# Performance work log

Measured on AMD Instinct MI355X. Metric: run time of the kernel, lower is better.

Reference implementation:

```python
import math
import jax
import jax.numpy as jnp
from jax import lax
import numpy as np

D_MODEL = 1024
BATCH = 8
SEQ = 4096
DEPTH = 2

CTX_LEN = 256
GRID_W = 64
ROPE_BASE = 10000.0
F32 = jnp.float32
NEG_INF = -1e30
LN_EPS = 1e-6

HY_W = 256
HY_ORDER = 2
HY_DIRS = 2
HY_EMB = 33
HY_FFN = 64
HY_MIN_DECAY = math.log(1e-2) / 1.5
HY_MAX_DECAY = math.log(1e-2) / 0.3

SWA_HEADS = 4
SWA_KV = 2
SWA_HD = 64
SWA_WIN = 128
SWA_BLOCK = 128

RW_HEADS = 4
RW_HD = 64
RW_W = RW_HEADS * RW_HD
RW_DECAY_R = 64
RW_AAA_R = 64
RW_GATE_R = 128
RW_GN_EPS = 64e-5

DF_HEADS = 4
DF_HD = 32
DF_VD = 2 * DF_HD
DF_W = DF_HEADS * DF_VD
DF_BLOCK = 128

N_BRANCH = 4
BR_W = 256
D_FF = 2816
DN_ALPHA = (2 * DEPTH) ** 0.25
DN_BETA = (8 * DEPTH) ** -0.25

SWA_SIZES = (SWA_HEADS * SWA_HD, SWA_KV * SWA_HD, SWA_KV * SWA_HD)
RW_SIZES = (RW_W, RW_W, RW_W, RW_DECAY_R, RW_DECAY_R, RW_AAA_R, RW_GATE_R, RW_GATE_R)
DF_SIZES = (DF_W, DF_W, DF_W)
IN_SIZES = (3 * HY_W, sum(SWA_SIZES), sum(RW_SIZES), sum(DF_SIZES), N_BRANCH * D_MODEL)
IN_COLS = sum(IN_SIZES)


def split_at(t, sizes):
    return jnp.split(t, np.cumsum(sizes)[:-1].tolist(), axis=-1)


def layer_norm(x, g=None, b=None):
    xf = x.astype(F32)
    mu = jnp.mean(xf, -1, keepdims=True)
    var = jnp.mean(jnp.square(xf - mu), -1, keepdims=True)
    y = (xf - mu) * lax.rsqrt(var + LN_EPS)
    if g is not None:
        y = y * g + b
    return y.astype(x.dtype)


def modulate(x, shift, scale):
    return layer_norm(x) * (1 + scale) + shift


def dwconv3(x, w, b):
    xp = jnp.pad(x, ((0, 0), (1, 1), (0, 0)))
    return xp[:, :-2] * w[0] + x * w[1] + xp[:, 2:] * w[2] + b


def axial_rope(x):
    L, d = x.shape[1], x.shape[-1]
    rows = L // GRID_W
    row = jnp.repeat(jnp.arange(rows), GRID_W)
    col = jnp.tile(jnp.arange(GRID_W), rows)
    nf = d // 4
    inv = ROPE_BASE ** (-jnp.arange(nf, dtype=F32) / nf)
    bshape = (L,) + (1,) * (x.ndim - 3) + (nf,)
    xf = x.astype(F32)
    out = []
    for half, pos in enumerate((row, col)):
        ang = (pos.astype(F32)[:, None] * inv[None, :]).reshape(bshape)
        cos, sin = jnp.cos(ang), jnp.sin(ang)
        xh = xf[..., half * 2 * nf:(half + 1) * 2 * nf]
        x1, x2 = xh[..., :nf], xh[..., nf:]
        out += [x1 * cos - x2 * sin, x1 * sin + x2 * cos]
    return jnp.concatenate(out, -1).astype(x.dtype)


def sink_softmax(logit_list, sink_b):
    lead = logit_list[0].shape[:-1]
    z = jnp.concatenate([t.astype(F32) for t in logit_list]
                        + [jnp.broadcast_to(sink_b.astype(F32), lead + (1,))], -1)
    return jax.nn.softmax(z, -1)[..., :-1]


def hyena_spectrum(L, w1, b1, w2, b2, w3, freq):
    t = jnp.linspace(0.0, 1.0, L, dtype=F32)[:, None]
    bands = (HY_EMB - 1) // 2
    w = 2.0 * math.pi * jnp.arange(L, dtype=F32) / L
    fb = jnp.linspace(1e-4, bands - 1, bands, dtype=F32)
    ang = w[:, None] * fb[None, :]
    z = jnp.concatenate([t, jnp.cos(ang), -jnp.sin(ang)], -1)
    fr = freq.astype(F32)
    hdn = jnp.sin(fr * (z @ w1.astype(F32) + b1.astype(F32)))
    hdn = jnp.sin(fr * (hdn @ w2.astype(F32) + b2.astype(F32)))
    filt = (hdn @ w3.astype(F32)).reshape(L, HY_ORDER, HY_DIRS, HY_W)
    deltas = jnp.abs(jnp.linspace(HY_MIN_DECAY, HY_MAX_DECAY, HY_W, dtype=F32))
    filt = filt * jnp.exp(-t * deltas[None, :])[:, None, None, :]
    filt = filt / jnp.sum(jnp.abs(filt), axis=(0, 2), keepdims=True)
    fwd, bwd = filt[:, :, 0], filt[:, :, 1]
    kern = jnp.concatenate([fwd, jnp.zeros_like(fwd[:1]), bwd[:0:-1]], axis=0)
    return jnp.fft.rfft(kern, axis=0)


def fft_longconv(z, kf, bias):
    L = z.shape[1]
    zf = jnp.fft.rfft(z.astype(F32), n=2 * L, axis=1)
    y = jnp.fft.irfft(zf * kf[None], n=2 * L, axis=1)[:, :L]
    return (y + z * bias).astype(z.dtype)


def hyena_mix(p, conv_w, conv_b, kf, bias):
    v, x1, x2 = jnp.split(dwconv3(p, conv_w, conv_b), 3, -1)
    zz = x1 * fft_longconv(v, kf[:, 0], bias[0])
    return x2 * fft_longconv(zz, kf[:, 1], bias[1])


def hyena_branch(p, pc, need_ctx, conv_w, conv_b, fw1, fb1, fw2, fb2, fw3, ffreq, bias):
    kf = hyena_spectrum(p.shape[1], fw1, fb1, fw2, fb2, fw3, ffreq)
    y = hyena_mix(p, conv_w, conv_b, kf, bias)
    yc = None
    if need_ctx:
        kfc = hyena_spectrum(pc.shape[1], fw1, fb1, fw2, fb2, fw3, ffreq)
        yc = hyena_mix(pc, conv_w, conv_b, kfc, bias)
    return y, yc


def swa_latent(q, k, v, kc, vc, sink):
    B, L = q.shape[:2]
    nb = L // SWA_BLOCK
    G = SWA_HEADS // SWA_KV
    scale = SWA_HD ** -0.5
    qb = q.reshape(B, nb, SWA_BLOCK, SWA_KV, G, SWA_HD)

    def band(t):
        tp = jnp.pad(t, ((0, 0), (SWA_BLOCK, SWA_BLOCK), (0, 0), (0, 0)))
        tp = tp.reshape(B, nb + 2, SWA_BLOCK, SWA_KV, SWA_HD)
        return jnp.concatenate([tp[:, :-2], tp[:, 1:-1], tp[:, 2:]], axis=2)

    kb, vb = band(k), band(v)
    s_loc = jnp.einsum('bnqkgd,bnskd->bnkgqs', qb, kb).astype(F32) * scale
    s_ctx = jnp.einsum('bnqkgd,bckd->bnkgqc', qb, kc).astype(F32) * scale
    blk = jnp.arange(nb)[:, None, None]
    qpos = blk * SWA_BLOCK + jnp.arange(SWA_BLOCK)[None, :, None]
    kpos = (blk - 1) * SWA_BLOCK + jnp.arange(3 * SWA_BLOCK)[None, None, :]
    valid = (jnp.abs(kpos - qpos) <= SWA_WIN) & (kpos >= 0) & (kpos < L)
    s_loc = jnp.where(valid[None, :, None, None], s_loc, NEG_INF)
    p = sink_softmax([s_loc, s_ctx], sink.reshape(SWA_KV, G)[:, :, None, None])
    nl = 3 * SWA_BLOCK
    o = (jnp.einsum('bnkgqs,bnskd->bnqkgd', p[..., :nl].astype(v.dtype), vb)
         + jnp.einsum('bnkgqc,bckd->bnqkgd', p[..., nl:].astype(v.dtype), vc))
    return o.reshape(B, L, SWA_HEADS * SWA_HD)


def swa_context(qc, kc, vc, sink):
    B, C = qc.shape[:2]
    G = SWA_HEADS // SWA_KV
    qg = qc.reshape(B, C, SWA_KV, G, SWA_HD)
    s = jnp.einsum('bqkgd,bckd->bkgqc', qg, kc).astype(F32) * SWA_HD ** -0.5
    p = sink_softmax([s], sink.reshape(SWA_KV, G)[:, :, None, None])
    o = jnp.einsum('bkgqc,bckd->bqkgd', p.astype(vc.dtype), vc)
    return o.reshape(B, C, SWA_HEADS * SWA_HD)


def swa_branch(p, pc, need_ctx, sink):
    B, L = p.shape[:2]
    C = pc.shape[1]
    q, k, v = split_at(p, SWA_SIZES)
    qc, kc, vc = split_at(pc, SWA_SIZES)
    q = axial_rope(q.reshape(B, L, SWA_HEADS, SWA_HD))
    k = axial_rope(k.reshape(B, L, SWA_KV, SWA_HD))
    v = v.reshape(B, L, SWA_KV, SWA_HD)
    kc = kc.reshape(B, C, SWA_KV, SWA_HD)
    vc = vc.reshape(B, C, SWA_KV, SWA_HD)
    y = swa_latent(q, k, v, kc, vc, sink)
    yc = swa_context(qc.reshape(B, C, SWA_HEADS, SWA_HD), kc, vc, sink) if need_ctx else None
    return y, yc


def rwkv_streams(p, mu, w0, w2, a0, a2, g2, k_k, k_a):
    B, L = p.shape[:2]
    pp = jnp.pad(p, ((0, 0), (1, 1), (0, 0)))
    p = p + (0.5 * (pp[:, :-2] + pp[:, 2:]) - p) * mu
    r, k, v, wd_f, wd_b, ad, gd_f, gd_b = split_at(p, RW_SIZES)

    def heads(t):
        return t.reshape(B, L, RW_HEADS, RW_HD)

    def decay(wd, w0d, w2d):
        wlog = -jax.nn.softplus(-(w0d + jnp.tanh(wd) @ w2d)) - 0.5
        return jnp.exp(-jnp.exp(wlog.astype(F32)))

    a = jax.nn.sigmoid(a0 + ad @ a2)
    kk = heads(k * k_k).astype(F32)
    kk = kk / jnp.maximum(jnp.sqrt(jnp.sum(kk * kk, -1, keepdims=True)), 1e-12)
    k = k * (1 + (a - 1) * k_a)
    g_f = jax.nn.sigmoid(gd_f) @ g2[0]
    g_b = jax.nn.sigmoid(gd_b) @ g2[1]
    return (heads(r), heads(k), heads(v), kk, heads(a),
            heads(decay(wd_f, w0[0], w2[0])), heads(decay(wd_b, w0[1], w2[1])),
            heads(g_f), heads(g_b))


def rwkv_scan(state0, r, dec, k, v, kk, a, reverse, emit):
    xs = tuple(jnp.moveaxis(t.astype(F32), 1, 0) for t in (r, dec, k, v, kk, a))

    def step(S, inp):
        r_t, w_t, k_t, v_t, kk_t, a_t = inp
        sa = jnp.einsum('bhvk,bhk->bhv', S, -kk_t)
        S = (S * w_t[:, :, None, :] + sa[..., None] * (kk_t * a_t)[:, :, None, :]
             + v_t[..., None] * k_t[:, :, None, :])
        return S, (jnp.einsum('bhvk,bhk->bhv', S, r_t) if emit else None)

    S, out = lax.scan(step, state0, xs, reverse=reverse)
    return S, (jnp.moveaxis(out, 0, 1) if emit else None)


def rwkv_out(o_f, o_b, r, k, v, g_f, g_b, r_k, lnx_g, lnx_b):
    B, L = r.shape[:2]
    gam = lnx_g.reshape(RW_HEADS, RW_HD)
    bet = lnx_b.reshape(RW_HEADS, RW_HD)

    def gn(o):
        mu = jnp.mean(o, -1, keepdims=True)
        var = jnp.mean(jnp.square(o - mu), -1, keepdims=True)
        return (o - mu) * lax.rsqrt(var + RW_GN_EPS) * gam + bet

    bonus = jnp.sum(r * k * r_k, -1, keepdims=True) * v
    y = (gn(o_f) + bonus) * g_f + (gn(o_b) + bonus) * g_b
    return y.reshape(B, L, RW_W).astype(v.dtype)


def rwkv_branch(p, pc, need_ctx, mu, w0, w2, a0, a2, g2, k_k, k_a, r_k, lnx_g, lnx_b):
    r, k, v, kk, a, d_f, d_b, g_f, g_b = rwkv_streams(p, mu, w0, w2, a0, a2, g2, k_k, k_a)
    rc, kc, vc, kkc, ac, dc_f, dc_b, gc_f, gc_b = rwkv_streams(pc, mu, w0, w2, a0, a2, g2, k_k, k_a)
    S0 = jnp.zeros((p.shape[0], RW_HEADS, RW_HD, RW_HD), F32)
    Sf, oc_f = rwkv_scan(S0, rc, dc_f, kc, vc, kkc, ac, False, need_ctx)
    Sb, oc_b = rwkv_scan(S0, rc, dc_b, kc, vc, kkc, ac, True, need_ctx)
    _, o_f = rwkv_scan(Sf, r, d_f, k, v, kk, a, False, True)
# ... rest of the reference not shown
```

## Files before the change

### kernel.hip

```cpp
#include <hip/hip_runtime.h>
#include <hip/hip_cooperative_groups.h>
#include <cstdio>
#include <cstdint>
namespace cg = cooperative_groups;

#define DI __device__ __forceinline__
typedef unsigned short bf16_t;
typedef short bf16x8 __attribute__((ext_vector_type(8)));
typedef float f32x4 __attribute__((ext_vector_type(4)));

constexpr int D = 1024, NB = 8, SL = 4096, CL = 256;
constexpr int ML = NB * SL, MC = NB * CL, MT = ML + MC;
constexpr int KEYS = SL + CL;
constexpr int NTHR = 512;
constexpr float DN_ALPHA = 1.41421356237f;
constexpr size_t UNIT = (size_t)MT * 512;

constexpr size_t WB_IN = 0;
constexpr size_t WB_GATE = WB_IN + (size_t)3328 * 1024 * 2;
constexpr size_t WB_BR = WB_GATE + (size_t)4096 * 1024 * 2;
constexpr size_t WB_OUT = WB_BR + (size_t)4 * 1024 * 256 * 2;
constexpr size_t WB_UP = WB_OUT + (size_t)1024 * 1024 * 2;
constexpr size_t WB_DOWN = WB_UP + (size_t)5632 * 1024 * 2;
constexpr size_t WB_END = WB_DOWN + (size_t)1024 * 2816 * 2;
// ... 445 lines not shown
        v = (f <= 16) ? cosf(ang) : -sinf(ang);
      }
      Z[tt * 36 + f] = v;
    }
    __syncthreads();
    for (int i = tid; i < 16 * 64; i += NTHR) {
      int tt = i >> 6, f = i & 63; float s = b1[f];
      for (int k = 0; k < 33; ++k) s += Z[tt * 36 + k] * W1[k * 64 + f];
      H1[tt * 64 + f] = sinf(fr[f] * s);
    }
    __syncthreads();
    for (int i = tid; i < 16 * 64; i += NTHR) {
      int tt = i >> 6, f = i & 63; float s = b2[f];
      for (int k = 0; k < 64; ++k) s += H1[tt * 64 + k] * W2[k * 64 + f];
      H2[tt * 64 + f] = sinf(fr[f] * s);
    }
    __syncthreads();
    float a0[16], a1[16];
#pragma unroll
    for (int i = 0; i < 16; ++i) { a0[i] = 0.f; a1[i] = 0.f; }
    for (int k = 0; k < 64; ++k) {
      float wa = w3[k * 1024 + tid], wb = w3[k * 1024 + 512 + tid];
#pragma unroll
      for (int i = 0; i < 16; ++i) { float h = H2[i * 64 + k]; a0[i] += h * wa; a1[i] += h * wb; }
    }
    {
      int w = tid & 255;
      float delta = fabsf(-3.0701134573253944f + (-15.350567286626972f + 3.0701134573253944f) * (float)w / 255.f);
#pragma unroll
      for (int i = 0; i < 16; ++i) {
        float tn = (float)(t0 + i) / (float)(Lf - 1);
        float dec = expf(-tn * delta);
        dst[(size_t)(t0 + i) * 1024 + tid] = a0[i] * dec;
        dst[(size_t)(t0 + i) * 1024 + 512 + tid] = a1[i] * dec;
      }
    }
  }
}

DI float2 cmul(float2 a, float2 b) { return make_float2(a.x * b.x - a.y * b.y, a.x * b.y + a.y * b.x); }
DI float2 cmulc(float2 a, float2 b) { return make_float2(a.x * b.x + a.y * b.y, a.y * b.x - a.x * b.y); }
DI void fft_dif(float2* X, const float2* W) {
  const int tid = my_tid();
  for (int ls = 12; ls >= 0; --ls) {
    const int span = 1 << ls;
    __syncthreads();
#pragma unroll
    for (int i = 0; i < 8; ++i) {
      int bf = tid + i * 512; int pos = bf & (span - 1); int i0 = ((bf >> ls) << (ls + 1)) + pos; int i1 = i0 + span;
      float2 a = X[i0], b = X[i1]; float2 w = W[span - 1 + pos];
      X[i0] = make_float2(a.x + b.x, a.y + b.y);
      X[i1] = cmul(make_float2(a.x - b.x, a.y - b.y), w);
    }
  }
  __syncthreads();
}
DI void fft_dit_inv(float2* X, const float2* W) {
  const int tid = my_tid();
  for (int ls = 0; ls <= 12; ++ls) {
    const int span = 1 << ls;
    __syncthreads();
#pragma unroll
    for (int i = 0; i < 8; ++i) {
      int bf = tid + i * 512; int pos = bf & (span - 1); int i0 = ((bf >> ls) << (ls + 1)) + pos; int i1 = i0 + span;
      float2 a = X[i0], b = X[i1]; float2 w = W[span - 1 + pos];
      float2 t = cmulc(b, w);
      X[i0] = make_float2(a.x + t.x, a.y + t.y);
      X[i1] = make_float2(a.x - t.x, a.y - t.y);
    }
  }
  __syncthreads();
}
DI void load_twiddles(const Params& p, float2* W) {
  const float2* tw = (const float2*)(p.ws + MISC_TW);
  for (int i = my_tid(); i < 8191; i += NTHR) {
    const int ls = 31 - __clz(i + 1); const int pos = i + 1 - (1 << ls);
    W[i] = tw[pos << (12 - ls)];
  }
}

DI void ph_kf(const Params& p, int l, char* smem) {
  float2* X = (float2*)smem; float2* W = X + 8192; float* red = (float*)(W + 8192);
  const int tid = my_tid(), lane = tid & 63, wid = tid >> 6;
  const float* rawf = (const float*)(p.ws + R_RAWF);
  float2* kf = (float2*)(p.ws + OFF_KF);
  bool tw = false;
  for (int u = blockIdx.x; u < 256; u += gridDim.x) {
    if (!tw) { load_twiddles(p, W); tw = true; }
    const int o = u >> 7, c = (u & 127) * 2;
    float2 fw[8], bw[8]; float sa = 0.f, sb = 0.f;
#pragma unroll
    for (int i = 0; i < 8; ++i) {
      int t = tid + i * 512;
      fw[i] = *(const float2*)(rawf + (size_t)t * 1024 + o * 512 + c);
      bw[i] = *(const float2*)(rawf + (size_t)t * 1024 + o * 512 + 256 + c);
      sa += fabsf(fw[i].x) + fabsf(bw[i].x); sb += fabsf(fw[i].y) + fabsf(bw[i].y);
    }
    sa = wave_sum(sa); sb = wave_sum(sb);
    __syncthreads();
    if (lane == 0) { red[wid * 2] = sa; red[wid * 2 + 1] = sb; }
    __syncthreads();
    float ta = 0.f, tb = 0.f;
#pragma unroll
    for (int w = 0; w < 8; ++w) { ta += red[w * 2]; tb += red[w * 2 + 1]; }
    const float ia = 1.f / ta, ib = 1.f / tb;
#pragma unroll
    for (int i = 0; i < 8; ++i) {
      int t = tid + i * 512;
      X[t] = make_float2(fw[i].x * ia, fw[i].y * ib);
      if (t >= 1) X[8192 - t] = make_float2(bw[i].x * ia, bw[i].y * ib);
      else X[4096] = make_float2(0.f, 0.f);
    }
    fft_dif(X, W);
    float2* ka = kf + (size_t)(o * 256 + c) * 8192; float2* kb = ka + 8192;
#pragma unroll 4
    for (int i = 0; i < 16; ++i) {
      int pidx = tid + i * 512;
      int k = (int)(__brev((unsigned)pidx) >> 19);
      int k2 = (8192 - k) & 8191;
      int p2 = (int)(__brev((unsigned)k2) >> 19);
      float2 c1 = X[pidx], c2 = X[p2];
      float2 A = make_float2(0.5f * (c1.x + c2.x), 0.5f * (c1.y - c2.y));
      float2 Bv = make_float2(0.5f * (c1.y + c2.y), -0.5f * (c1.x - c2.x));
      ka[pidx] = A; kb[pidx] = Bv;
    }
    __syncthreads();
  }
  if (l == 0) {
    const float* rawc = (const float*)(p.ws + MISC_RAWC);
    float* G = (float*)(p.ws + MISC_GCTX);
    for (int u = blockIdx.x * 8 + wid; u < 512; u += gridDim.x * 8) {
      int o = u >> 8, c = u & 255; float f[4], b[4]; float s = 0.f;
#pragma unroll
      for (int i = 0; i < 4; ++i) {
        int t = lane + i * 64;
        f[i] = rawc[(size_t)t * 1024 + o * 512 + c]; b[i] = rawc[(size_t)t * 1024 + o * 512 + 256 + c];
        s += fabsf(f[i]) + fabsf(b[i]);
      }
      s = wave_sum(s); float inv = 1.f / s;
#pragma unroll
      for (int i = 0; i < 4; ++i) {
        int t = lane + i * 64;
        G[(size_t)u * 512 + 256 + t] = f[i] * inv;
        if (t >= 1) G[(size_t)u * 512 + 256 - t] = b[i] * inv;
      }
      if (lane == 0) G[(size_t)u * 512] = 0.f;
    }
  }
}

DI void ph_ln(const float* __restrict__ src_lat, const float* __restrict__ src_ctx, float* dst_lat, float* dst_ctx,
              const float* __restrict__ ag, const float* __restrict__ ab, bf16_t* U, const float* __restrict__ mod, int sh_off, int nrows) {
  const int lane = my_tid() & 63, wid = my_tid() >> 6;
  for (int row = blockIdx.x * 8 + wid; row < nrows; row += gridDim.x * 8) {
    const float* src = row < ML ? src_lat + (size_t)row * D : src_ctx + (size_t)(row - ML) * D;
    float4 v[4];
#pragma unroll
    for (int i = 0; i < 4; ++i) v[i] = *(const float4*)(src + i * 256 + lane * 4);
    float s = 0.f;
#pragma unroll
    for (int i = 0; i < 4; ++i) s += v[i].x + v[i].y + v[i].z + v[i].w;
    float mu = wave_sum(s) * (1.f / 1024.f);
    float q = 0.f;
#pragma unroll
    for (int i = 0; i < 4; ++i) { v[i].x -= mu; v[i].y -= mu; v[i].z -= mu; v[i].w -= mu; q += v[i].x * v[i].x + v[i].y * v[i].y + v[i].z * v[i].z + v[i].w * v[i].w; }
    float rs = rsqrtf(wave_sum(q) * (1.f / 1024.f) + 1e-6f);
#pragma unroll
    for (int i = 0; i < 4; ++i) { v[i].x *= rs; v[i].y *= rs; v[i].z *= rs; v[i].w *= rs; }
    if (ag) {
      float* dst = row < ML ? dst_lat + (size_t)row * D : dst_ctx + (size_t)(row - ML) * D;
#pragma unroll
      for (int i = 0; i < 4; ++i) {
        float4 gg = *(const float4*)(ag + i * 256 + lane * 4), bb = *(const float4*)(ab + i * 256 + lane * 4);
        v[i].x = v[i].x * gg.x + bb.x; v[i].y = v[i].y * gg.y + bb.y; v[i].z = v[i].z * gg.z + bb.z; v[i].w = v[i].w * gg.w + bb.w;
        *(float4*)(dst + i * 256 + lane * 4) = v[i];
      }
      if (U) {
        s = 0.f;
#pragma unroll
        for (int i = 0; i < 4; ++i) s += v[i].x + v[i].y + v[i].z + v[i].w;
        mu = wave_sum(s) * (1.f / 1024.f); q = 0.f;
#pragma unroll
        for (int i = 0; i < 4; ++i) { v[i].x -= mu; v[i].y -= mu; v[i].z -= mu; v[i].w -= mu; q += v[i].x * v[i].x + v[i].y * v[i].y + v[i].z * v[i].z + v[i].w * v[i].w; }
        rs = rsqrtf(wave_sum(q) * (1.f / 1024.f) + 1e-6f);
#pragma unroll
        for (int i = 0; i < 4; ++i) { v[i].x *= rs; v[i].y *= rs; v[i].z *= rs; v[i].w *= rs; }
      }
    }
    if (U) {
      const float* m = mod + (size_t)mod_idx(row) * 6144 + sh_off;
#pragma unroll
      for (int i = 0; i < 4; ++i) {
        float4 sh = *(const float4*)(m + i * 256 + lane * 4), sc = *(const float4*)(m + 1024 + i * 256 + lane * 4);
        uint2 o; o.x = pack2(v[i].x * (1.f + sc.x) + sh.x, v[i].y * (1.f + sc.y) + sh.y);
        o.y = pack2(v[i].z * (1.f + sc.z) + sh.z, v[i].w * (1.f + sc.w) + sh.w);
        *(uint2*)(U + (size_t)row * D + i * 256 + lane * 4) = o;
      }
    }
  }
}

DI void ph_inproj(const Params& p, char* smem) {
  const bf16_t* U = (const bf16_t*)(p.ws + R_U);
  const bf16_t* Bt = (const bf16_t*)(p.ws + WB_IN);
  const int lane = my_tid() & 63, wid = my_tid() >> 6, wm = wid >> 2, wn = wid & 3, g = lane >> 4, r16 = lane & 15;
  for (int it = 0;; ++it) {
    int mtile, ntile;
    if (!next_tile(it, 136, 13, mtile, ntile)) break;
    f32x4 acc[8][4]; zero_acc256(acc);
    gemm_glds256(acc, U, 1024, (long)mtile * 256, Bt + (size_t)ntile * 256 * 1024, 1024, 1024, smem);
    int b, key0;
    if (mtile < 128) { b = mtile >> 4; key0 = (mtile & 15) * 256; } else { b = mtile - 128; key0 = SL; }
    const int wc0 = ntile * 256 + wn * 64;
    bf16_t* tbase = nullptr; int tcols = 0, tcol0 = 0;
    if (wc0 < 768) { tbase = (bf16_t*)(p.ws + R_PHY); tcols = 768; tcol0 = wc0; }
    else if (wc0 >= 1152 && wc0 < 1280) { tbase = (bf16_t*)(p.ws + R_VTSW); tcols = 128; tcol0 = wc0 - 1152; }
    else if (wc0 >= 1792 && wc0 < 2048) { tbase = (bf16_t*)(p.ws + R_VTDF); tcols = 256; tcol0 = wc0 - 1792; }
    if (tbase) {
#pragma unroll
      for (int mt = 0; mt < 8; ++mt)
#pragma unroll
        for (int nt = 0; nt < 4; ++nt) {
          int col = tcol0 + r16 * 4 + nt;
          int key = key0 + wm * 128 + mt * 16 + g * 4;
          uint2 o; o.x = pack2(acc[mt][nt][0], acc[mt][nt][1]); o.y = pack2(acc[mt][nt][2], acc[mt][nt][3]);
          *(uint2*)(tbase + ((size_t)b * tcols + col) * KEYS + key) = o;
        }
    } else if (wc0 < 3264) {
      bf16_t* rb; int ld, c0;
      if (wc0 < 1152) { rb = (bf16_t*)(p.ws + R_PSW); ld = 384; c0 = wc0 - 768; }
      else if (wc0 < 1792) { rb = (bf16_t*)(p.ws + R_PDF); ld = 512; c0 = wc0 - 1280; }
      else { rb = (bf16_t*)(p.ws + R_PRW); ld = 1216; c0 = wc0 - 2048; }
      const int col = c0 + r16 * 4;
#pragma unroll
      for (int mt = 0; mt < 8; ++mt)
#pragma unroll
        for (int j = 0; j < 4; ++j) {
          size_t row = (size_t)mtile * 256 + wm * 128 + mt * 16 + g * 4 + j;
          uint2 o; o.x = pack2(acc[mt][0][j], acc[mt][1][j]); o.y = pack2(acc[mt][2][j], acc[mt][3][j]);
          *(uint2*)(rb + row * ld + col) = o;
        }
    }
  }
}

DI float hy_conv3(const bf16_t* __restrict__ P, int t, int len, float w0, float w1, float w2, float bias) {
  float a = t >= 1 ? bf2f(P[t - 1]) : 0.f, b = bf2f(P[t]), c = (t + 1 < len) ? bf2f(P[t + 1]) : 0.f;
  return w0 * a + w1 * b + w2 * c + bias;
}
DI void ph_hyena(const Params& p, int l, char* smem) {
  float2* X = (float2*)smem; float2* W = X + 8192;
  const int tid = my_tid();
  const bf16_t* PT = (const bf16_t*)(p.ws + R_PHY);
  const float2* kf = (const float2*)(p.ws + OFF_KF);
  const float* cw = p.in[7] + (size_t)l * 3 * 768; const float* cb = p.in[8] + (size_t)l * 768;
  const float* hb = p.in[15] + (size_t)l * 512;
  bf16_t* Y = (bf16_t*)(p.ws + R_YHY);
  bool tw = false;
  for (int u = blockIdx.x; u < 1024; u += gridDim.x) {
    if (!tw) { load_twiddles(p, W); tw = true; }
    const int bp = u >> 8, c = u & 255; const int b0 = bp * 2, b1 = b0 + 1;
    const bf16_t* P0 = PT + ((size_t)b0 * 768) * KEYS; const bf16_t* P1 = PT + ((size_t)b1 * 768) * KEYS;
    float wv0 = cw[c], wv1 = cw[768 + c], wv2 = cw[1536 + c], bv = cb[c];
    float wa0 = cw[256 + c], wa1 = cw[768 + 256 + c], wa2 = cw[1536 + 256 + c], ba = cb[256 + c];
    float wb0 = cw[512 + c], wb1 = cw[768 + 512 + c], wb2 = cw[1536 + 512 + c], bb = cb[512 + c];
    const float bias0 = hb[c], bias1 = hb[256 + c];
    float2 vv[8];
    __syncthreads();
#pragma unroll
    for (int i = 0; i < 8; ++i) {
      int t = tid + i * 512;
      vv[i].x = hy_conv3(P0 + (size_t)c * KEYS, t, SL, wv0, wv1, wv2, bv);
      vv[i].y = hy_conv3(P1 + (size_t)c * KEYS, t, SL, wv0, wv1, wv2, bv);
      X[t] = vv[i]; X[t + 4096] = make_float2(0.f, 0.f);
    }
    fft_dif(X, W);
    {
      const float2* H = kf + (size_t)c * 8192;
#pragma unroll 4
      for (int i = 0; i < 16; ++i) { int q = tid + i * 512; X[q] = cmul(X[q], H[q]); }
    }
    fft_dit_inv(X, W);
    float2 zz[8];
#pragma unroll
    for (int i = 0; i < 8; ++i) {
      int t = tid + i * 512;
      float2 y = X[t];
      float x1a = hy_conv3(P0 + (size_t)(256 + c) * KEYS, t, SL, wa0, wa1, wa2, ba);
      float x1b = hy_conv3(P1 + (size_t)(256 + c) * KEYS, t, SL, wa0, wa1, wa2, ba);
      zz[i].x = x1a * (y.x * (1.f / 8192.f) + bias0 * vv[i].x);
      zz[i].y = x1b * (y.y * (1.f / 8192.f) + bias0 * vv[i].y);
    }
    __syncthreads();
#pragma unroll
    for (int i = 0; i < 8; ++i) { int t = tid + i * 512; X[t] = zz[i]; X[t + 4096] = make_float2(0.f, 0.f); }
    fft_dif(X, W);
    {
      const float2* H = kf + (size_t)(256 + c) * 8192;
#pragma unroll 4
      for (int i = 0; i < 16; ++i) { int q = tid + i * 512; X[q] = cmul(X[q], H[q]); }
    }
    fft_dit_inv(X, W);
#pragma unroll
    for (int i = 0; i < 8; ++i) {
      int t = tid + i * 512;
      float2 y = X[t];
      float x2a = hy_conv3(P0 + (size_t)(512 + c) * KEYS, t, SL, wb0, wb1, wb2, bb);
      float x2b = hy_conv3(P1 + (size_t)(512 + c) * KEYS, t, SL, wb0, wb1, wb2, bb);
      float oa = x2a * (y.x * (1.f / 8192.f) + bias1 * zz[i].x);
      float ob = x2b * (y.y * (1.f / 8192.f) + bias1 * zz[i].y);
      Y[((size_t)b0 * SL + t) * 256 + c] = (bf16_t)f2bf(oa);
// ... 223 lines not shown
        uint4 v = *(const uint4*)(S + sid * SU + row * 256 + h * 64 + ck * 8);
        if (j == 0) q0 = v; else if (j == 1) q1 = v; else q2 = v;
      }
    };
    auto SC_SSTORE = [&](int buf) {
#pragma unroll
      for (int j = 0; j < 3; ++j) {
        int idx = tid + j * 512; int st = idx >> 8;
        uint4 v = j == 0 ? q0 : (j == 1 ? q1 : q2);
        float4 lo = make_float4(bflo(v.x), bfhi(v.x), bflo(v.y), bfhi(v.y));
        float4 hi = make_float4(bflo(v.z), bfhi(v.z), bflo(v.w), bfhi(v.w));
        if (st == 5) { lo.x = 1.f - lo.x; lo.y = 1.f - lo.y; lo.z = 1.f - lo.z; lo.w = 1.f - lo.w; hi.x = 1.f - hi.x; hi.y = 1.f - hi.y; hi.z = 1.f - hi.z; hi.w = 1.f - hi.w; }
        char* base = smem + buf * 49152 + idx * 32;
        *(float4*)(base) = lo; *(float4*)(base + 16) = hi;
      }
    };
    auto FLUSH = [&](int ci) {
      const int s = tid >> 4, part = tid & 15;
      unsigned v = *(const unsigned*)(smem + 98304 + (ci & 1) * 2048 + s * 64 + part * 4);
      long row = scan_row(b, dir, ci * T + s);
      *(unsigned*)(O + row * 256 + h * 64 + rg * 32 + part * 2) = v;
    };
    __syncthreads();
    SC_GLOAD(0);
    SC_SSTORE(0);
    __syncthreads();
    f32x2 st0 = {0.f, 0.f}, st1 = {0.f, 0.f}, st2 = {0.f, 0.f}, st3 = {0.f, 0.f};
    const int rsub = lane >> 3, ks = lane & 7;
    const int lrow = (wid & 3) * 8 + rsub;
    const int vrow = rg * 32 + lrow;
    struct Step { f32x2 r[4], k[4], kk[4], b[4], w[4]; float v; };
    auto LOADSTEP = [&](Step& x, const char* B, int s) {
#pragma unroll
      for (int hh = 0; hh < 2; ++hh) {
        const float4 r = *(const float4*)(B + (0 * T + s) * 256 + ks * 32 + hh * 16);
        const float4 k = *(const float4*)(B + (1 * T + s) * 256 + ks * 32 + hh * 16);
        const float4 kk = *(const float4*)(B + (3 * T + s) * 256 + ks * 32 + hh * 16);
        const float4 bb = *(const float4*)(B + (4 * T + s) * 256 + ks * 32 + hh * 16);
        const float4 w = *(const float4*)(B + (5 * T + s) * 256 + ks * 32 + hh * 16);
        x.r[2 * hh] = (f32x2){r.x, r.y}; x.r[2 * hh + 1] = (f32x2){r.z, r.w};
        x.k[2 * hh] = (f32x2){k.x, k.y}; x.k[2 * hh + 1] = (f32x2){k.z, k.w};
        x.kk[2 * hh] = (f32x2){kk.x, kk.y}; x.kk[2 * hh + 1] = (f32x2){kk.z, kk.w};
        x.b[2 * hh] = (f32x2){bb.x, bb.y}; x.b[2 * hh + 1] = (f32x2){bb.z, bb.w};
        x.w[2 * hh] = (f32x2){w.x, w.y}; x.w[2 * hh + 1] = (f32x2){w.z, w.w};
      }
      x.v = *(const float*)(B + (2 * T + s) * 256 + vrow * 4);
    };
    for (int ci = 0; ci < NCH; ++ci) {
      if (ci + 1 < NCH) { SC_GLOAD(ci + 1); }
      if (ci > 0) FLUSH(ci - 1);
      if (wid < 4) {
        const char* B = smem + (ci & 1) * 49152;
        bf16_t* ob = (bf16_t*)(smem + 98304 + (ci & 1) * 2048);
        Step nx; LOADSTEP(nx, B, 0);
#pragma unroll 2
        for (int s = 0; s < T; ++s) {
          const Step c = nx;
          LOADSTEP(nx, B, (s + 1 < T) ? s + 1 : s);
          f32x2 pa = st0 * c.kk[0] + st1 * c.kk[1];
          f32x2 pb = st2 * c.kk[2] + st3 * c.kk[3];
          pa = pa + pb;
          float sa = -(pa.x + pa.y);
          sa = sum8(sa);
          const f32x2 sa2 = {sa, sa}; const f32x2 v2 = {c.v, c.v};
          st0 = st0 * c.w[0] + sa2 * c.b[0] + v2 * c.k[0];
          st1 = st1 * c.w[1] + sa2 * c.b[1] + v2 * c.k[1];
          st2 = st2 * c.w[2] + sa2 * c.b[2] + v2 * c.k[2];
          st3 = st3 * c.w[3] + sa2 * c.b[3] + v2 * c.k[3];
          f32x2 oa = st0 * c.r[0] + st1 * c.r[1];
          f32x2 ob2 = st2 * c.r[2] + st3 * c.r[3];
          oa = oa + ob2;
          float o = sum8(oa.x + oa.y);
          if (ks == 0) ob[s * 32 + lrow] = (bf16_t)f2bf(o);
        }
      }
      if (ci + 1 < NCH) { SC_SSTORE((ci + 1) & 1); }
      __syncthreads();
    }
    FLUSH(NCH - 1);
  }
}

template <bool DIFF>
DI void attn_unit(const Params& p, int l, int b, int h, int qrow0, int qpos0, int kb_lo, int kb_hi, int kc_lo, char* smem) {
  const int tid = my_tid(), lane = tid & 63, wid = tid >> 6, g = lane >> 4, r16 = lane & 15;
  const bf16_t* QK = (const bf16_t*)(p.ws + (DIFF ? R_PDF : R_PSW));
  const int ldq = DIFF ? 512 : 384;
  const int qc0 = h * 64;
  const int kc0 = 256 + (DIFF ? h * 64 : (h >> 1) * 64);
  const bf16_t* VT = DIFF ? (const bf16_t*)(p.ws + R_VTDF) + ((size_t)b * 256 + h * 64) * KEYS
                          : (const bf16_t*)(p.ws + R_VTSW) + ((size_t)b * 128 + (h >> 1) * 64) * KEYS;
  const int nblk = (kb_hi - kb_lo) + (68 - kc_lo);
  const float sc = (DIFF ? 0.17677669529663687f : 0.125f) * 1.4426950408889634f;
  bf16x8 qf[2];
  {
    const bf16_t* qp = QK + (size_t)(qrow0 + wid * 16 + r16) * ldq + qc0 + g * 8;
    qf[0] = *(const bf16x8*)(qp); qf[1] = *(const bf16x8*)(qp + 32);
  }
  constexpr int NC = DIFF ? 2 : 1;
  float m[NC], lsum[NC];
  f32x4 O[NC][4];
#pragma unroll
  for (int c = 0; c < NC; ++c) {
    if (DIFF) { m[c] = -1e30f; lsum[c] = 0.f; }
    else { m[c] = p.in[16][l * 4 + h] * 1.4426950408889634f; lsum[c] = (g == 0) ? 1.f : 0.f; }
#pragma unroll
    for (int dt = 0; dt < 4; ++dt) O[c][dt] = (f32x4){0.f, 0.f, 0.f, 0.f};
  }
  const int lr = tid >> 3, lc = tid & 7;
  uint4 rk, rv;
#define AT_GLOAD(i)                                                                                   \
  do {                                                                                                \
    int kb = (i) < (kb_hi - kb_lo) ? kb_lo + (i) : kc_lo + ((i) - (kb_hi - kb_lo));                    \
    long krow = kb < 64 ? (long)b * SL + kb * 64 + lr : (long)ML + b * CL + (kb - 64) * 64 + lr;       \
    rk = *(const uint4*)(QK + krow * ldq + kc0 + lc * 8);                                             \
    rv = *(const uint4*)(VT + (size_t)lr * KEYS + kb * 64 + lc * 8);                                  \
  } while (0)
#define AT_SSTORE(buf)                                                                                \
  do {                                                                                                \
    *(uint4*)(smem + (buf) * 18432 + lr * 128 + ((lc ^ (lr & 7)) << 4)) = rk;                         \
    *(uint4*)(smem + (buf) * 18432 + 9216 + lr * 144 + lc * 16) = rv;                                 \
  } while (0)
  __syncthreads();
  AT_GLOAD(0);
  AT_SSTORE(0);
  __syncthreads();
  const int qpos = qpos0 + wid * 16 + r16;
  for (int i = 0; i < nblk; ++i) {
    if (i + 1 < nblk) AT_GLOAD(i + 1);
    const int kb = i < (kb_hi - kb_lo) ? kb_lo + i : kc_lo + (i - (kb_hi - kb_lo));
    const bool masked = (!DIFF) && (kb < 64);
    const char* Kt = smem + (i & 1) * 18432; const char* Vt = Kt + 9216;
    f32x4 S[NC][4];
#pragma unroll
    for (int kt = 0; kt < 4; ++kt) {
      bf16x8 k0 = *(const bf16x8*)(Kt + (kt * 16 + r16) * 128 + ((g ^ (r16 & 7)) << 4));
      bf16x8 k1 = *(const bf16x8*)(Kt + (kt * 16 + r16) * 128 + (((4 + g) ^ (r16 & 7)) << 4));
      if (DIFF) {
        S[0][kt] = __builtin_amdgcn_mfma_f32_16x16x32_bf16(k0, qf[0], (f32x4){0.f, 0.f, 0.f, 0.f}, 0, 0, 0);
        S[NC - 1][kt] = __builtin_amdgcn_mfma_f32_16x16x32_bf16(k1, qf[1], (f32x4){0.f, 0.f, 0.f, 0.f}, 0, 0, 0);
      } else {
        f32x4 t = __builtin_amdgcn_mfma_f32_16x16x32_bf16(k0, qf[0], (f32x4){0.f, 0.f, 0.f, 0.f}, 0, 0, 0);
        S[0][kt] = __builtin_amdgcn_mfma_f32_16x16x32_bf16(k1, qf[1], t, 0, 0, 0);
      }
    }
    bf16x8 pf[NC][2];
#pragma unroll
    for (int c = 0; c < NC; ++c) {
      float mx = -1e30f;
#pragma unroll
      for (int kt = 0; kt < 4; ++kt)
#pragma unroll
        for (int j = 0; j < 4; ++j) {
          float v = S[c][kt][j] * sc;
          if (masked) { int kpos = kb * 64 + kt * 16 + g * 4 + j; int dd = kpos - qpos; if (dd > 128 || dd < -128) v = -1e30f; }
          S[c][kt][j] = v; mx = fmaxf(mx, v);
        }
      mx = fmaxf(mx, __shfl_xor(mx, 16)); mx = fmaxf(mx, __shfl_xor(mx, 32));
      float mn = fmaxf(m[c], mx);
      float alpha = __builtin_amdgcn_exp2f(m[c] - mn);
      m[c] = mn;
      float ps = 0.f;
      unsigned pk[8];
#pragma unroll
      for (int kt = 0; kt < 4; ++kt) {
        float e0 = __builtin_amdgcn_exp2f(S[c][kt][0] - mn), e1 = __builtin_amdgcn_exp2f(S[c][kt][1] - mn), e2 = __builtin_amdgcn_exp2f(S[c][kt][2] - mn), e3 = __builtin_amdgcn_exp2f(S[c][kt][3] - mn);
        ps += (e0 + e1) + (e2 + e3);
        pk[kt * 2] = pack2(e0, e1); pk[kt * 2 + 1] = pack2(e2, e3);
      }
      lsum[c] = lsum[c] * alpha + ps;
#pragma unroll
      for (int dt = 0; dt < 4; ++dt) { O[c][dt][0] *= alpha; O[c][dt][1] *= alpha; O[c][dt][2] *= alpha; O[c][dt][3] *= alpha; }
      union { unsigned u[4]; bf16x8 v; } cv;
      cv.u[0] = pk[0]; cv.u[1] = pk[1]; cv.u[2] = pk[2]; cv.u[3] = pk[3]; pf[c][0] = cv.v;
      cv.u[0] = pk[4]; cv.u[1] = pk[5]; cv.u[2] = pk[6]; cv.u[3] = pk[7]; pf[c][1] = cv.v;
    }
#pragma unroll
    for (int dt = 0; dt < 4; ++dt)
#pragma unroll
      for (int s2 = 0; s2 < 2; ++s2) {
        union { uint2 u[2]; bf16x8 v; } vf;
        vf.u[0] = *(const uint2*)(Vt + (dt * 16 + r16) * 144 + (2 * s2) * 32 + g * 8);
        vf.u[1] = *(const uint2*)(Vt + (dt * 16 + r16) * 144 + (2 * s2 + 1) * 32 + g * 8);
#pragma unroll
        for (int c = 0; c < NC; ++c) O[c][dt] = __builtin_amdgcn_mfma_f32_16x16x32_bf16(vf.v, pf[c][s2], O[c][dt], 0, 0, 0);
      }
    if (i + 1 < nblk) AT_SSTORE((i + 1) & 1);
    __syncthreads();
  }
#undef AT_GLOAD
#undef AT_SSTORE
  float linv[NC];
#pragma unroll
  for (int c = 0; c < NC; ++c) { float t = lsum[c]; t += __shfl_xor(t, 16); t += __shfl_xor(t, 32); linv[c] = 1.f / t; }
  const size_t orow = (size_t)(qrow0 + wid * 16 + r16);
  if (!DIFF) {
    bf16_t* Y = (bf16_t*)(p.ws + R_YSW);
#pragma unroll
    for (int dt = 0; dt < 4; ++dt) {
      uint2 o; o.x = pack2(O[0][dt][0] * linv[0], O[0][dt][1] * linv[0]); o.y = pack2(O[0][dt][2] * linv[0], O[0][dt][3] * linv[0]);
      *(uint2*)(Y + orow * 256 + h * 64 + dt * 16 + g * 4) = o;
    }
  } else {
    const float lam_init = 0.8f - 0.6f * __expf(-0.3f * (float)l);
    float d1 = 0.f, d2 = 0.f;
    if (lane < 32) { d1 = p.in[28][l * 32 + lane] * p.in[29][l * 32 + lane]; d2 = p.in[30][l * 32 + lane] * p.in[31][l * 32 + lane]; }
    d1 = wave_sum(d1); d2 = wave_sum(d2);
    const float lam = expf(d1) - expf(d2) + lam_init;
    float ov[4][4]; float ss = 0.f;
#pragma unroll
    for (int dt = 0; dt < 4; ++dt)
#pragma unroll
      for (int j = 0; j < 4; ++j) { float v = O[0][dt][j] * linv[0] - lam * O[NC - 1][dt][j] * linv[NC - 1]; ov[dt][j] = v; ss += v * v; }
    ss += __shfl_xor(ss, 16); ss += __shfl_xor(ss, 32);
    const float rms = rsqrtf(ss * (1.f / 64.f) + 1e-5f) * (1.f - lam_init);
    const float* sg = p.in[32] + l * 64;
    bf16_t* Y = (bf16_t*)(p.ws + R_YDF);
#pragma unroll
    for (int dt = 0; dt < 4; ++dt) {
      const int d0 = dt * 16 + g * 4;
      uint2 o; o.x = pack2(ov[dt][0] * rms * sg[d0], ov[dt][1] * rms * sg[d0 + 1]); o.y = pack2(ov[dt][2] * rms * sg[d0 + 2], ov[dt][3] * rms * sg[d0 + 3]);
      *(uint2*)(Y + orow * 256 + h * 64 + d0) = o;
    }
  }
}

DI void ph_attn(const Params& p, int l, char* smem) {
  const bool need_ctx = (l == 0);
  const int n_sw = 1024 + (need_ctx ? 64 : 0);
  const int n_df = 1024 + (need_ctx ? 64 : 0);
  unsigned* ctr = (unsigned*)(p.ws + MISC_BAR + 64 + 64 * l);
  volatile int* slot = (volatile int*)(smem + 40960);
  for (;;) {
    __syncthreads();
    if (my_tid() == 0) *slot = (int)__hip_atomic_fetch_add(ctr, 1u, __ATOMIC_RELAXED, __HIP_MEMORY_SCOPE_AGENT);
    __syncthreads();
    const int u = *slot;
    if (u >= n_sw + n_df) break;
    if (u < n_df) {
      if (u < 1024) { int b = u >> 7, h = (u >> 5) & 3, n = u & 31; attn_unit<true>(p, l, b, h, b * SL + n * 128, n * 128, 0, 64, 64, smem); }
      else { int v = u - 1024; int b = v >> 3, h = (v >> 1) & 3, n = v & 1; attn_unit<true>(p, l, b, h, ML + b * CL + n * 128, 0, 0, 0, 64, smem); }
    } else {
      int w = u - n_df;
      if (w < 1024) {
        int b = w >> 7, h = (w >> 5) & 3, n = w & 31;
        int lo = (n - 1) * 2; if (lo < 0) lo = 0; int hi = (n + 2) * 2; if (hi > 64) hi = 64;
        attn_unit<false>(p, l, b, h, b * SL + n * 128, n * 128, lo, hi, 64, smem);
      } else { int v = w - 1024; int b = v >> 3, h = (v >> 1) & 3, n = v & 1; attn_unit<false>(p, l, b, h, ML + b * CL + n * 128, 0, 0, 0, 64, smem); }
    }
  }
}

DI void ph_rwout(const Params& p, int l) {
  const int lane = my_tid() & 63, wid = my_tid() >> 6;
  const bf16_t* S = (const bf16_t*)(p.ws + R_STR); const bf16_t* Gs = (const bf16_t*)(p.ws + R_G);
  const bf16_t* OF = (const bf16_t*)(p.ws + R_OF); const bf16_t* OB = (const bf16_t*)(p.ws + R_OB);
  bf16_t* Y = (bf16_t*)(p.ws + R_YRW);
  const size_t SU = (size_t)MT * 256;
  const float4 rk = *(const float4*)(p.in[25] + (size_t)l * 256 + lane * 4);
  const float4 gam = *(const float4*)(p.in[26] + (size_t)l * 256 + lane * 4);
  const float4 bet = *(const float4*)(p.in[27] + (size_t)l * 256 + lane * 4);
  const int nrows = (l == 0) ? MT : ML;
  for (int row = blockIdx.x * 8 + wid; row < nrows; row += gridDim.x * 8) {
    const size_t o = (size_t)row * 256 + lane * 4;
    uint2 ur = *(const uint2*)(S + o), uk = *(const uint2*)(S + SU + o), uv = *(const uint2*)(S + 2 * SU + o);
    uint2 uf = *(const uint2*)(OF + o), ub = *(const uint2*)(OB + o), ugf = *(const uint2*)(Gs + o), ugb = *(const uint2*)(Gs + SU + o);
    float r[4] = {bflo(ur.x), bfhi(ur.x), bflo(ur.y), bfhi(ur.y)};
    float k[4] = {bflo(uk.x), bfhi(uk.x), bflo(uk.y), bfhi(uk.y)};
    float v[4] = {bflo(uv.x), bfhi(uv.x), bflo(uv.y), bfhi(uv.y)};
    float f[4] = {bflo(uf.x), bfhi(uf.x), bflo(uf.y), bfhi(uf.y)};
    float bb[4] = {bflo(ub.x), bfhi(ub.x), bflo(ub.y), bfhi(ub.y)};
    float gf[4] = {bflo(ugf.x), bfhi(ugf.x), bflo(ugf.y), bfhi(ugf.y)};
    float gb[4] = {bflo(ugb.x), bfhi(ugb.x), bflo(ugb.y), bfhi(ugb.y)};
    const float rkv[4] = {rk.x, rk.y, rk.z, rk.w}; const float ga[4] = {gam.x, gam.y, gam.z, gam.w}; const float be[4] = {bet.x, bet.y, bet.z, bet.w};
    float bon = 0.f, sf = 0.f, sb = 0.f;
#pragma unroll
    for (int i = 0; i < 4; ++i) { bon += r[i] * k[i] * rkv[i]; sf += f[i]; sb += bb[i]; }
    bon = sum16(bon); float muf = sum16(sf) * (1.f / 64.f), mub = sum16(sb) * (1.f / 64.f);
    float qf = 0.f, qb = 0.f;
#pragma unroll
    for (int i = 0; i < 4; ++i) { f[i] -= muf; bb[i] -= mub; qf += f[i] * f[i]; qb += bb[i] * bb[i]; }
    float rsf = rsqrtf(sum16(qf) * (1.f / 64.f) + 64e-5f), rsb = rsqrtf(sum16(qb) * (1.f / 64.f) + 64e-5f);
    float y[4];
#pragma unroll
    for (int i = 0; i < 4; ++i) {
      float bn = bon * v[i];
      y[i] = (f[i] * rsf * ga[i] + be[i] + bn) * gf[i] + (bb[i] * rsb * ga[i] + be[i] + bn) * gb[i];
    }
    uint2 oo; oo.x = pack2(y[0], y[1]); oo.y = pack2(y[2], y[3]);
    *(uint2*)(Y + o) = oo;
  }
}

DI void ph_merge(const Params& p, int l, char* smem) {
  const bf16_t* U = (const bf16_t*)(p.ws + R_URE);
  const int lane = my_tid() & 63, wid = my_tid() >> 6, wm = wid >> 1, wn = wid & 1, g = lane >> 4, r16 = lane & 15;
  const int mtiles = (l == 0) ? 136 : 128;
  bf16_t* ACC = (bf16_t*)(p.ws + R_ACC);
  for (int it = 0;; ++it) {
    int mtile, ntile;
    if (!next_tile(it, mtiles, 8, mtile, ntile)) break;
    uint2 accS[4][4];
#pragma unroll
    for (int mt = 0; mt < 4; ++mt)
#pragma unroll
      for (int nt = 0; nt < 4; ++nt) accS[mt][nt] = make_uint2(0u, 0u);
    for (int j = 0; j < 4; ++j) {
      uint2 pb[4][4];
      {
        f32x4 accB[4][4]; zero_acc<4>(accB);
        const size_t yoff = (j == 0) ? R_YHY : (j == 1) ? R_YSW : (j == 2) ? R_YRW : R_YDF;
        gemm_main<4, false>(accB, (const bf16_t*)(p.ws + yoff), 256, RowPlain{(long)mtile * 256}, (const bf16_t*)(p.ws + WB_BR) + ((size_t)j * 1024 + ntile * 128) * 256, 256, 256, smem);
#pragma unroll
        for (int mt = 0; mt < 4; ++mt)
#pragma unroll
          for (int nt = 0; nt < 4; ++nt) { pb[mt][nt].x = pack2(accB[mt][nt][0], accB[mt][nt][1]); pb[mt][nt].y = pack2(accB[mt][nt][2], accB[mt][nt][3]); }
      }
      f32x4 accG[4][4]; zero_acc<4>(accG);
      gemm_main<4, false>(accG, U, 1024, RowPlain{(long)mtile * 256}, (const bf16_t*)(p.ws + WB_GATE) + ((size_t)j * 1024 + ntile * 128) * 1024, 1024, 1024, smem);
#pragma unroll
      for (int mt = 0; mt < 4; ++mt)
#pragma unroll
        for (int nt = 0; nt < 4; ++nt) {
          float v0 = bflo(accS[mt][nt].x) + sigmoidf_(accG[mt][nt][0]) * bflo(pb[mt][nt].x);
          float v1 = bfhi(accS[mt][nt].x) + sigmoidf_(accG[mt][nt][1]) * bfhi(pb[mt][nt].x);
          float v2 = bflo(accS[mt][nt].y) + sigmoidf_(accG[mt][nt][2]) * bflo(pb[mt][nt].y);
          float v3 = bfhi(accS[mt][nt].y) + sigmoidf_(accG[mt][nt][3]) * bfhi(pb[mt][nt].y);
          accS[mt][nt].x = pack2(v0, v1); accS[mt][nt].y = pack2(v2, v3);
        }
    }
#pragma unroll
    for (int mt = 0; mt < 4; ++mt) {
      const int col = ntile * 128 + wn * 64 + r16 * 4;
      const size_t row = (size_t)mtile * 256 + wm * 64 + mt * 16 + g * 4;
      uint2 o;
      o.x = (accS[mt][0].x & 0xffffu) | (accS[mt][1].x << 16); o.y = (accS[mt][2].x & 0xffffu) | (accS[mt][3].x << 16);
      *(uint2*)(ACC + (row + 0) * 1024 + col) = o;
      o.x = (accS[mt][0].x >> 16) | (accS[mt][1].x & 0xffff0000u); o.y = (accS[mt][2].x >> 16) | (accS[mt][3].x & 0xffff0000u);
      *(uint2*)(ACC + (row + 1) * 1024 + col) = o;
      o.x = (accS[mt][0].y & 0xffffu) | (accS[mt][1].y << 16); o.y = (accS[mt][2].y & 0xffffu) | (accS[mt][3].y << 16);
      *(uint2*)(ACC + (row + 2) * 1024 + col) = o;
      o.x = (accS[mt][0].y >> 16) | (accS[mt][1].y & 0xffff0000u); o.y = (accS[mt][2].y >> 16) | (accS[mt][3].y & 0xffff0000u);
      *(uint2*)(ACC + (row + 3) * 1024 + col) = o;
    }
  }
}

DI void ph_resgemm(const Params& p, int l, const bf16_t* A, int K, const bf16_t* Bt, const float* hsrc_lat, const float* hsrc_ctx, int gate_off, char* smem) {
  const int lane = my_tid() & 63, wid = my_tid() >> 6, wm = wid >> 1, wn = wid & 1, g = lane >> 4, r16 = lane & 15;
  const int mtiles = (l == 0) ? 136 : 128;
  const float* mod = (const float*)(p.ws + MISC_MOD) + (size_t)l * 9 * 6144;
  float* hc = (float*)(p.ws + OFF_HC);
  for (int it = 0;; ++it) {
    int mtile, ntile;
    if (!next_tile(it, mtiles, 8, mtile, ntile)) break;
    f32x4 acc[4][4]; zero_acc<4>(acc);
    gemm_glds(acc, A, K, RowPlain{(long)mtile * 256}, Bt + (size_t)ntile * 128 * K, K, K, smem, (const bf16_t*)(p.ws + MISC_ZERO));
    const int b = mtile < 128 ? (mtile >> 4) : 8;
    const float* gt = mod + (size_t)b * 6144 + gate_off;
    const int col = ntile * 128 + wn * 64 + r16 * 4;
    const float4 gv = *(const float4*)(gt + col);
#pragma unroll
    for (int mt = 0; mt < 4; ++mt)
#pragma unroll
      for (int e = 0; e < 4; ++e) {
        const int row = mtile * 256 + wm * 64 + mt * 16 + g * 4 + e;
        const float* hs; float* hd;
        if (row < ML) { size_t o = (size_t)row * D + col; hs = hsrc_lat + o; hd = p.out + o; }
        else { size_t o = (size_t)(row - ML) * D + col; hs = hsrc_ctx + o; hd = hc + o; }
        const float4 h = *(const float4*)hs;
        float4 r;
        r.x = DN_ALPHA * h.x + gv.x * acc[mt][0][e]; r.y = DN_ALPHA * h.y + gv.y * acc[mt][1][e];
        r.z = DN_ALPHA * h.z + gv.z * acc[mt][2][e]; r.w = DN_ALPHA * h.w + gv.w * acc[mt][3][e];
        *(float4*)hd = r;
      }
  }
}

DI void ph_ffnup(const Params& p, int l, char* smem) {
  const bf16_t* U = (const bf16_t*)(p.ws + R_U);
  const bf16_t* Bt = (const bf16_t*)(p.ws + WB_UP);
  bf16_t* HID = (bf16_t*)(p.ws + R_HID);
  const float* cw = p.in[38] + (size_t)l * 3 * 5632; const float* cb = p.in[39] + (size_t)l * 5632;
  const int tid = my_tid(), lane = tid & 63, wid = tid >> 6, wm = wid >> 2, wn = wid & 3, g = lane >> 4, r16 = lane & 15;
  const int mtiles = (l == 0) ? 152 : 136;
  constexpr int TS = 528;
  for (int it = 0;; ++it) {
    int mtile, ntile;
    if (!next_tile(it, mtiles, 22, mtile, ntile)) break;
    long rowbase; int tt, len;
    if (mtile < 136) { int b = mtile / 17; tt = mtile % 17; len = SL; rowbase = (long)b * SL; }
    else { int v = mtile - 136; int b = v >> 1; tt = v & 1; len = CL; rowbase = (long)ML + b * CL; }
    f32x4 acc[8][4]; zero_acc256(acc);
    gemm_glds256(acc, U, 1024, rowbase + tt * 254 - 1, Bt + (size_t)ntile * 256 * 1024, 1024, 1024, smem);
#pragma unroll
    for (int mt = 0; mt < 8; ++mt)
#pragma unroll
      for (int e = 0; e < 4; ++e) {
        uint2 o; o.x = pack2(acc[mt][0][e], acc[mt][1][e]); o.y = pack2(acc[mt][2][e], acc[mt][3][e]);
        *(uint2*)(smem + (wm * 128 + mt * 16 + g * 4 + e) * TS + (wn * 64 + r16 * 4) * 2) = o;
      }
    __syncthreads();
    {
      const int ch = tid & 127, rgp = tid >> 7; const int ca = ntile * 128 + ch, cbx = 2816 + ca;
      const float a0 = cw[ca], a1 = cw[5632 + ca], a2 = cw[2 * 5632 + ca], ab = cb[ca];
      const float b0 = cw[cbx], b1 = cw[5632 + cbx], b2 = cw[2 * 5632 + cbx], bb = cb[cbx];
      for (int r = 1 + rgp; r <= 254; r += 4) {
        const int tok = tt * 254 - 1 + r;
        if (tok < len) {
          const char* Tr = smem + r * TS + ch * 2;
          const float pa = tok >= 1 ? bf2f(*(const bf16_t*)(Tr - TS)) : 0.f, pb_ = tok >= 1 ? bf2f(*(const bf16_t*)(Tr - TS + 256)) : 0.f;
          const float na = tok + 1 < len ? bf2f(*(const bf16_t*)(Tr + TS)) : 0.f, nb = tok + 1 < len ? bf2f(*(const bf16_t*)(Tr + TS + 256)) : 0.f;
          const float av = a0 * pa + a1 * bf2f(*(const bf16_t*)(Tr)) + a2 * na + ab;
          const float bv = b0 * pb_ + b1 * bf2f(*(const bf16_t*)(Tr + 256)) + b2 * nb + bb;
          HID[(size_t)(rowbase + tok) * 2816 + ca] = (bf16_t)f2bf(siluf_(av) * bv);
        }
      }
    }
  }
}

#ifndef REP_PREP
#define REP_PREP 1
#endif
#ifndef REP_GEMM
#define REP_GEMM 1
#endif
#ifndef REP_HY
#define REP_HY 1
#endif
#ifndef REP_RWP
#define REP_RWP 1
#endif
#ifndef REP_SCAN
#define REP_SCAN 1
#endif
#ifndef REP_ATTN
#define REP_ATTN 1
#endif
#ifndef PH_END
#define PH_END 24
#endif
DI void grid_barrier(unsigned* bar, unsigned& epoch) {
  __syncthreads();
  epoch += 1;
  if (my_tid() == 0) {
    __threadfence();
    const unsigned target = epoch * gridDim.x;
    __hip_atomic_fetch_add(bar, 1u, __ATOMIC_RELAXED, __HIP_MEMORY_SCOPE_AGENT);
    while (__hip_atomic_load(bar, __ATOMIC_RELAXED, __HIP_MEMORY_SCOPE_AGENT) < target) __builtin_amdgcn_s_sleep(1);
    __threadfence();
  }
  __syncthreads();
}
#define SYNC_OR_RET(idx) do { if ((idx) + 1 >= PH_END) return; if ((idx) == 0) grid.sync(); else grid_barrier((unsigned*)(p.ws + MISC_BAR), epoch); } while (0)
template <int l>
DI void run_layer(const Params& p, cg::grid_group& grid, char* smem, unsigned& epoch) {
  const float* mod = (const float*)(p.ws + MISC_MOD) + (size_t)l * 9 * 6144;
  float* hc = (float*)(p.ws + OFF_HC);
  const float* hl_src = (l == 0) ? p.in[0] : p.out;
  const float* hc_src = (l == 0) ? p.in[2] : hc;
  constexpr int B0 = l * 12;
  if (l == 0) {
    ph_convert(p, 0, smem);
    ph_ada(p, smem);
    hy_rawfilter(p, 0, SL, (float*)(p.ws + R_RAWF), smem);
    hy_rawfilter(p, 0, CL, (float*)(p.ws + MISC_RAWC), smem);
    SYNC_OR_RET(B0 + 0);
    ph_kf(p, 0, smem);
    ph_ln(hl_src, hc_src, nullptr, nullptr, nullptr, nullptr, (bf16_t*)(p.ws + R_U), mod, 0, MT);
    SYNC_OR_RET(B0 + 1);
  }
// ... 68 lines not shown
```

Before: 8.278 ms.

## Prefetch LN rows, lazy softmax rescale, and use glds GEMM in merge

```diff
diff --git a/kernel.hip b/kernel.hip
--- a/kernel.hip
+++ b/kernel.hip
@@ -621,11 +621,26 @@
 DI void ph_ln(const float* __restrict__ src_lat, const float* __restrict__ src_ctx, float* dst_lat, float* dst_ctx,
               const float* __restrict__ ag, const float* __restrict__ ab, bf16_t* U, const float* __restrict__ mod, int sh_off, int nrows) {
   const int lane = my_tid() & 63, wid = my_tid() >> 6;
-  for (int row = blockIdx.x * 8 + wid; row < nrows; row += gridDim.x * 8) {
-    const float* src = row < ML ? src_lat + (size_t)row * D : src_ctx + (size_t)(row - ML) * D;
+  const int stride = gridDim.x * 8;
+  float4 nv[4];
+  {
+    const int row = blockIdx.x * 8 + wid;
+    if (row < nrows) {
+      const float* src = row < ML ? src_lat + (size_t)row * D : src_ctx + (size_t)(row - ML) * D;
+#pragma unroll
+      for (int i = 0; i < 4; ++i) nv[i] = *(const float4*)(src + i * 256 + lane * 4);
+    }
+  }
+  for (int row = blockIdx.x * 8 + wid; row < nrows; row += stride) {
     float4 v[4];
 #pragma unroll
-    for (int i = 0; i < 4; ++i) v[i] = *(const float4*)(src + i * 256 + lane * 4);
+    for (int i = 0; i < 4; ++i) v[i] = nv[i];
+    if (row + stride < nrows) {
+      const int r2 = row + stride;
+      const float* src2 = r2 < ML ? src_lat + (size_t)r2 * D : src_ctx + (size_t)(r2 - ML) * D;
+#pragma unroll
+      for (int i = 0; i < 4; ++i) nv[i] = *(const float4*)(src2 + i * 256 + lane * 4);
+    }
     float s = 0.f;
 #pragma unroll
     for (int i = 0; i < 4; ++i) s += v[i].x + v[i].y + v[i].z + v[i].w;
@@ -1155,25 +1170,31 @@
       for (int kt = 0; kt < 4; ++kt)
 #pragma unroll
         for (int j = 0; j < 4; ++j) {
-          float v = S[c][kt][j] * sc;
-          if (masked) { int kpos = kb * 64 + kt * 16 + g * 4 + j; int dd = kpos - qpos; if (dd > 128 || dd < -128) v = -1e30f; }
-          S[c][kt][j] = v; mx = fmaxf(mx, v);
+          float v = S[c][kt][j];
+          if (masked) { int kpos = kb * 64 + kt * 16 + g * 4 + j; int dd = kpos - qpos; if (dd > 128 || dd < -128) v = -3e38f; S[c][kt][j] = v; }
+          mx = fmaxf(mx, v);
         }
+      mx *= sc;
       mx = fmaxf(mx, __shfl_xor(mx, 16)); mx = fmaxf(mx, __shfl_xor(mx, 32));
-      float mn = fmaxf(m[c], mx);
-      float alpha = __builtin_amdgcn_exp2f(m[c] - mn);
-      m[c] = mn;
+      const float mn = fmaxf(m[c], mx);
+      const bool grow = mn > m[c];
       float ps = 0.f;
       unsigned pk[8];
 #pragma unroll
       for (int kt = 0; kt < 4; ++kt) {
-        float e0 = __builtin_amdgcn_exp2f(S[c][kt][0] - mn), e1 = __builtin_amdgcn_exp2f(S[c][kt][1] - mn), e2 = __builtin_amdgcn_exp2f(S[c][kt][2] - mn), e3 = __builtin_amdgcn_exp2f(S[c][kt][3] - mn);
+        float e0 = __builtin_amdgcn_exp2f(fmaf(S[c][kt][0], sc, -mn)), e1 = __builtin_amdgcn_exp2f(fmaf(S[c][kt][1], sc, -mn));
+        float e2 = __builtin_amdgcn_exp2f(fmaf(S[c][kt][2], sc, -mn)), e3 = __builtin_amdgcn_exp2f(fmaf(S[c][kt][3], sc, -mn));
         ps += (e0 + e1) + (e2 + e3);
         pk[kt * 2] = pack2(e0, e1); pk[kt * 2 + 1] = pack2(e2, e3);
       }
-      lsum[c] = lsum[c] * alpha + ps;
-#pragma unroll
-      for (int dt = 0; dt < 4; ++dt) { O[c][dt][0] *= alpha; O[c][dt][1] *= alpha; O[c][dt][2] *= alpha; O[c][dt][3] *= alpha; }
+      if (__builtin_amdgcn_ballot_w64(grow) != 0ull) {
+        const float alpha = __builtin_amdgcn_exp2f(m[c] - mn);
+        m[c] = mn;
+        lsum[c] *= alpha;
+#pragma unroll
+        for (int dt = 0; dt < 4; ++dt) { O[c][dt][0] *= alpha; O[c][dt][1] *= alpha; O[c][dt][2] *= alpha; O[c][dt][3] *= alpha; }
+      }
+      lsum[c] += ps;
       union { unsigned u[4]; bf16x8 v; } cv;
       cv.u[0] = pk[0]; cv.u[1] = pk[1]; cv.u[2] = pk[2]; cv.u[3] = pk[3]; pf[c][0] = cv.v;
       cv.u[0] = pk[4]; cv.u[1] = pk[5]; cv.u[2] = pk[6]; cv.u[3] = pk[7]; pf[c][1] = cv.v;
@@ -1313,14 +1334,14 @@
       {
         f32x4 accB[4][4]; zero_acc<4>(accB);
         const size_t yoff = (j == 0) ? R_YHY : (j == 1) ? R_YSW : (j == 2) ? R_YRW : R_YDF;
-        gemm_main<4, false>(accB, (const bf16_t*)(p.ws + yoff), 256, RowPlain{(long)mtile * 256}, (const bf16_t*)(p.ws + WB_BR) + ((size_t)j * 1024 + ntile * 128) * 256, 256, 256, smem);
+        gemm_glds(accB, (const bf16_t*)(p.ws + yoff), 256, RowPlain{(long)mtile * 256}, (const bf16_t*)(p.ws + WB_BR) + ((size_t)j * 1024 + ntile * 128) * 256, 256, 256, smem, (const bf16_t*)(p.ws + MISC_ZERO));
 #pragma unroll
         for (int mt = 0; mt < 4; ++mt)
 #pragma unroll
           for (int nt = 0; nt < 4; ++nt) { pb[mt][nt].x = pack2(accB[mt][nt][0], accB[mt][nt][1]); pb[mt][nt].y = pack2(accB[mt][nt][2], accB[mt][nt][3]); }
       }
       f32x4 accG[4][4]; zero_acc<4>(accG);
-      gemm_main<4, false>(accG, U, 1024, RowPlain{(long)mtile * 256}, (const bf16_t*)(p.ws + WB_GATE) + ((size_t)j * 1024 + ntile * 128) * 1024, 1024, 1024, smem);
+      gemm_glds(accG, U, 1024, RowPlain{(long)mtile * 256}, (const bf16_t*)(p.ws + WB_GATE) + ((size_t)j * 1024 + ntile * 128) * 1024, 1024, 1024, smem, (const bf16_t*)(p.ws + MISC_ZERO));
 #pragma unroll
       for (int mt = 0; mt < 4; ++mt)
 #pragma unroll
```

Result: faster. 8.055 ms (-2.7%).
